# Performance work log

Measured on AMD Instinct MI355X. Metric: run time of the kernel, lower is better.

## Reference

```python
import math
import jax, jax.numpy as jnp
from jax import lax

D_MODEL = 1024
BATCH = 8
SEQ = 4096
DEPTH = 2

GRID_W = 64
CTX_LEN = 256
N_EVEN = (DEPTH + 1) // 2
N_ODD = DEPTH // 2
EPS = 1e-6

NA_HEADS = 8
NA_HEAD_DIM = 64
D_A = NA_HEADS * NA_HEAD_DIM
NA_WIN_H_MAX = 8
NA_WIN_W = 16
D_B = 512
CONV_WIDTH = 31
D_IN_AB = 3 * D_A + 2 * D_B
ML_HEADS = 8
ML_QK_DIM = 64
ML_V_DIM = 128
D_CQK = ML_HEADS * ML_QK_DIM
D_CV = ML_HEADS * ML_V_DIM
ML_SHORT_CONV = 5
ML_CHUNK = 128
D_IN_C = 2 * D_CQK + 2 * D_CV + 4 * ML_HEADS
ROPE_BASE = 10000.0
D_FF = ((math.ceil(8 * D_MODEL / 3) + 255) // 256) * 256


def rms_norm(x, g):
    xf = x.astype(jnp.float32)
    y = xf * lax.rsqrt(jnp.mean(xf * xf, axis=-1, keepdims=True) + EPS)
    return (y * g.astype(jnp.float32)).astype(x.dtype)


def layer_norm(x, g, b):
    xf = x.astype(jnp.float32)
    mu = jnp.mean(xf, axis=-1, keepdims=True)
    var = jnp.mean(jnp.square(xf - mu), axis=-1, keepdims=True)
    y = (xf - mu) * lax.rsqrt(var + EPS)
    return (y * g.astype(jnp.float32) + b.astype(jnp.float32)).astype(x.dtype)


def modulate(x, g, shift, scale):
    return rms_norm(x, g) * (1 + scale) + shift


def depthwise_conv(x, w, b):
    width = w.shape[0]
    pad = width // 2
    y = lax.conv_general_dilated(x, w[:, None, :].astype(x.dtype), window_strides=(1,),
                                 padding=[(pad, width - 1 - pad)],
                                 dimension_numbers=('NWC', 'WIO', 'NWC'),
                                 feature_group_count=x.shape[-1])
    return y + b


def rope_1d(xa, pos):
    nf = xa.shape[-1] // 2
    inv = ROPE_BASE ** (-jnp.arange(nf, dtype=jnp.float32) / nf)
    ang = pos.astype(jnp.float32)[:, None] * inv[None, :]
    cos = jnp.cos(ang)[None, :, None, :]
    sin = jnp.sin(ang)[None, :, None, :]
    x1 = xa[..., :nf].astype(jnp.float32)
    x2 = xa[..., nf:].astype(jnp.float32)
    return jnp.concatenate([x1 * cos - x2 * sin, x1 * sin + x2 * cos], axis=-1).astype(xa.dtype)


def axial_rope(x, row_pos, col_pos):
    half = x.shape[-1] // 2
    return jnp.concatenate([rope_1d(x[..., :half], row_pos), rope_1d(x[..., half:], col_pos)], axis=-1)


def swiglu(h, w_gate, w_up, w_down):
    return (jax.nn.silu(h @ w_gate) * (h @ w_up)) @ w_down


def neighbourhood_attention(q, k, v, k_ctx, v_ctx, rpb):
    B, T, H, dh = q.shape
    rows = T // GRID_W
    win_h = min(NA_WIN_H_MAX, rows)
    n_loc = win_h * NA_WIN_W
    qg = q.reshape(B, rows, GRID_W, H, dh)
    kg = k.reshape(B, rows, GRID_W, H, dh)
    vg = v.reshape(B, rows, GRID_W, H, dh)
    col = jnp.arange(GRID_W)
    c0 = jnp.clip(col - NA_WIN_W // 2, 0, GRID_W - NA_WIN_W)
    col_idx = c0[:, None] + jnp.arange(NA_WIN_W)[None, :]
    col_rel = col_idx - col[:, None] + (NA_WIN_W - 1)
    rpb_cols = rpb[:, :, col_rel]

    def row_block(r):
        r0 = jnp.clip(r - win_h // 2, 0, rows - win_h)
        q_r = lax.dynamic_index_in_dim(qg, r, axis=1, keepdims=False)
        k_rows = lax.dynamic_slice_in_dim(kg, r0, win_h, axis=1)
        v_rows = lax.dynamic_slice_in_dim(vg, r0, win_h, axis=1)
        k_win = k_rows[:, :, col_idx]
        v_win = v_rows[:, :, col_idx]
        s_loc = jnp.einsum('bchd,bacwhd->bhcaw', q_r, k_win).astype(jnp.float32)
        row_rel = r0 + jnp.arange(win_h) - r + (NA_WIN_H_MAX - 1)
        bias = jnp.take(rpb_cols, row_rel, axis=1).transpose(0, 2, 1, 3)
        s_loc = (s_loc + bias[None].astype(jnp.float32)).reshape(B, H, GRID_W, n_loc)
        s_ctx = jnp.einsum('bchd,bnhd->bhcn', q_r, k_ctx).astype(jnp.float32)
        p = jax.nn.softmax(jnp.concatenate([s_loc, s_ctx], axis=-1), axis=-1).astype(v.dtype)
        p_loc = p[..., :n_loc].reshape(B, H, GRID_W, win_h, NA_WIN_W)
        p_ctx = p[..., n_loc:]
        return (jnp.einsum('bhcaw,bacwhd->bchd', p_loc, v_win)
                + jnp.einsum('bhcn,bnhd->bchd', p_ctx, v_ctx))

    o = lax.map(row_block, jnp.arange(rows))
    return o.transpose(1, 0, 2, 3, 4).reshape(B, T, H * dh)


def na_conv_mixer(h_lat, h_ctx, w_in, q_g, k_g, rpb, conv_w, conv_b, ln_g, ln_b, w_out, ctx_out):
    def project(h):
        B, T, _ = h.shape
        q, k, v, u, gt = jnp.split(h @ w_in, [D_A, 2 * D_A, 3 * D_A, 3 * D_A + D_B], axis=-1)
        heads = lambda a: a.reshape(B, T, NA_HEADS, NA_HEAD_DIM)
        q = rms_norm(heads(q), q_g) * NA_HEAD_DIM ** -0.5
        k = rms_norm(heads(k), k_g)
        return q, k, heads(v), u * jax.nn.sigmoid(gt)

    def conv_module(glu):
        y = depthwise_conv(glu, conv_w, conv_b)
        return jax.nn.silu(layer_norm(y, ln_g, ln_b))

    qc, kc, vc, glu_c = project(h_ctx)
    ql, kl, vl, glu_l = project(h_lat)
    att_lat = neighbourhood_attention(ql, kl, vl, kc, vc, rpb)
    out_lat = jnp.concatenate([att_lat, conv_module(glu_l)], axis=-1) @ w_out
    out_ctx = None
    if ctx_out:
        B, N = qc.shape[:2]
        s = jnp.einsum('bnhd,bmhd->bhnm', qc, kc).astype(jnp.float32)
        p = jax.nn.softmax(s, axis=-1).astype(vc.dtype)
        att_c = jnp.einsum('bhnm,bmhd->bnhd', p, vc).reshape(B, N, D_A)
        out_ctx = jnp.concatenate([att_c, conv_module(glu_c)], axis=-1) @ w_out
    return out_lat, out_ctx


def mlstm_chunkwise(q, k, v, ig, lf, state, return_h):
    B, H, T, dk = q.shape
    L = min(ML_CHUNK, T)
    nc = T // L

    def chunks(a):
        a = a.astype(jnp.float32).reshape(a.shape[:2] + (nc, L) + a.shape[3:])
        return jnp.moveaxis(a, 2, 0)

    causal = jnp.tril(jnp.ones((L, L), dtype=bool))

    def step(carry, xs):
        S, n, m = carry
        qc, kc, vc, igc, lfc = xs
        b = jnp.cumsum(lfc, axis=-1)
        b_end = b[..., -1]
        w_end = b_end[..., None] - b + igc
        m_new = jnp.maximum(b_end + m, jnp.max(w_end, axis=-1))
        decay = jnp.exp(b_end + m - m_new)
        wk = jnp.exp(w_end - m_new[..., None])
        S_new = decay[..., None, None] * S + jnp.einsum('bhl,bhlk,bhlv->bhkv', wk, kc, vc)
        n_new = decay[..., None] * n + jnp.einsum('bhl,bhlk->bhk', wk, kc)
        if not return_h:
            return (S_new, n_new, m_new), None
        g = b + m[..., None]
        dmat = jnp.where(causal, b[..., :, None] - b[..., None, :] + igc[..., None, :], -jnp.inf)
        m_q = jnp.maximum(g, jnp.max(dmat, axis=-1))
        p = jnp.exp(dmat - m_q[..., None]) * jnp.einsum('bhik,bhjk->bhij', qc, kc)
        inter = jnp.exp(g - m_q)
        num = inter[..., None] * jnp.einsum('bhik,bhkv->bhiv', qc, S) + jnp.einsum('bhij,bhjv->bhiv', p, vc)
        den = inter * jnp.einsum('bhik,bhk->bhi', qc, n) + jnp.sum(p, axis=-1)
        h = num / jnp.maximum(jnp.abs(den), jnp.exp(-m_q))[..., None]
        return (S_new, n_new, m_new), h

    carry, h = lax.scan(step, state, (chunks(q), chunks(k), chunks(v), chunks(ig), chunks(lf)))
    if return_h:
        h = jnp.moveaxis(h, 0, 2).reshape(B, H, T, -1)
    return h, carry


def mlstm_mixer(h_lat, h_ctx, w_in, conv_w, conv_b, gate_b, norm_g, w_out, row_pos, col_pos, ctx_out):
    def project(h, use_rope):
        B, T, _ = h.shape
        qk, v, o, gates = jnp.split(h @ w_in, [2 * D_CQK, 2 * D_CQK + D_CV, 2 * D_CQK + 2 * D_CV], axis=-1)
        qk = jax.nn.silu(depthwise_conv(qk, conv_w, conv_b))
        q, k = jnp.split(qk, 2, axis=-1)
        q = q.reshape(B, T, ML_HEADS, ML_QK_DIM) * ML_QK_DIM ** -0.5
        k = k.reshape(B, T, ML_HEADS, ML_QK_DIM)
        if use_rope:
            q = axial_rope(q, row_pos, col_pos)
            k = axial_rope(k, row_pos, col_pos)
        v = v.reshape(B, T, ML_HEADS, ML_V_DIM)
        heads = lambda a: jnp.transpose(a, (0, 2, 1, 3))
        g = jnp.transpose(gates.astype(jnp.float32) + gate_b.astype(jnp.float32), (0, 2, 1))
        ig_f, ig_b, fg_f, fg_b = jnp.split(g, 4, axis=1)
        return (heads(q), heads(k), heads(v), o, ig_f, ig_b,
                jax.nn.log_sigmoid(fg_f), jax.nn.log_sigmoid(fg_b))

    rev = lambda a: jnp.flip(a, axis=2)
    qc, kc, vc, oc, igf_c, igb_c, lff_c, lfb_c = project(h_ctx, False)
    ql, kl, vl, ol, igf_l, igb_l, lff_l, lfb_l = project(h_lat, True)
    B, H = ql.shape[:2]
    zero = (jnp.zeros((B, H, ML_QK_DIM, ML_V_DIM), jnp.float32),
            jnp.zeros((B, H, ML_QK_DIM), jnp.float32),
            jnp.zeros((B, H), jnp.float32))
    hcf, st_f = mlstm_chunkwise(qc, kc, vc, igf_c, lff_c, zero, ctx_out)
    hcb, st_b = mlstm_chunkwise(rev(qc), rev(kc), rev(vc), rev(igb_c), rev(lfb_c), zero, ctx_out)
    hlf, _ = mlstm_chunkwise(ql, kl, vl, igf_l, lff_l, st_f, True)
    hlb, _ = mlstm_chunkwise(rev(ql), rev(kl), rev(vl), rev(igb_l), rev(lfb_l), st_b, True)

    def finish(h, o):
        Bh, Hh, T, dv = h.shape
        h = rms_norm(jnp.transpose(h, (0, 2, 1, 3)), norm_g.reshape(Hh, dv)).reshape(Bh, T, Hh * dv)
        return (h.astype(o.dtype) * jax.nn.sigmoid(o)) @ w_out

    out_lat = finish(hlf + rev(hlb), ol)
    out_ctx = finish(hcf + rev(hcb), oc) if ctx_out else None
    return out_lat, out_ctx


def setup_inputs(seed: int = 0) -> dict:
    key = jax.random.key(seed)
    ks = iter(jax.random.split(key, 40))
    nrm = lambda shape, s: jax.random.normal(next(ks), shape, jnp.float32) * s
    D = D_MODEL
    inp = {}
    inp['x'] = nrm((BATCH, SEQ, D), 1.0)
    inp['c'] = nrm((BATCH, D), 1.0)
    inp['ctx'] = nrm((BATCH, CTX_LEN, D), 1.0)
    inp['c_ctx'] = nrm((D,), 1.0)
    inp['ada_w'] = nrm((DEPTH, D, 6 * D), 0.5 * D ** -0.5)
    inp['ada_b'] = nrm((DEPTH, 6 * D), 0.02)
    inp['norm_mix_g'] = 1.0 + nrm((DEPTH, D), 0.02)
    inp['norm_ffn_g'] = 1.0 + nrm((DEPTH, D), 0.02)
    inp['ffn_w_gate'] = nrm((DEPTH, D, D_FF), D ** -0.5)
    inp['ffn_w_up'] = nrm((DEPTH, D, D_FF), D ** -0.5)
    inp['ffn_w_down'] = nrm((DEPTH, D_FF, D), D_FF ** -0.5)
    inp['ab_w_in'] = nrm((N_EVEN, D, D_IN_AB), D ** -0.5)
    inp['na_q_norm_g'] = 1.0 + nrm((N_EVEN, NA_HEAD_DIM), 0.02)
    inp['na_k_norm_g'] = 1.0 + nrm((N_EVEN, NA_HEAD_DIM), 0.02)
    inp['na_rpb'] = nrm((N_EVEN, NA_HEADS, 2 * NA_WIN_H_MAX - 1, 2 * NA_WIN_W - 1), 0.1)
    inp['conv_w'] = nrm((N_EVEN, CONV_WIDTH, D_B), CONV_WIDTH ** -0.5)
    inp['conv_b'] = nrm((N_EVEN, D_B), 0.02)
    inp['conv_ln_g'] = 1.0 + nrm((N_EVEN, D_B), 0.02)
    inp['conv_ln_b'] = nrm((N_EVEN, D_B), 0.02)
    inp['ab_w_out'] = nrm((N_EVEN, D_A + D_B, D), (D_A + D_B) ** -0.5)
    inp['ml_w_in'] = nrm((N_ODD, D, D_IN_C), D ** -0.5)
    inp['ml_conv_w'] = nrm((N_ODD, ML_SHORT_CONV, 2 * D_CQK), ML_SHORT_CONV ** -0.5)
    inp['ml_conv_b'] = nrm((N_ODD, 2 * D_CQK), 0.02)
# ... rest of the reference not shown
```

## Files before the change

kernel.hip:

```cpp
#include <hip/hip_runtime.h>
#include <hip/hip_cooperative_groups.h>
#include <cstdio>
#include <cstdint>
namespace cg = cooperative_groups;
#ifndef REPMASK
#define REPMASK 0
#endif

namespace pg8 {
#define PG8_LAS __attribute__((address_space(3)))
typedef unsigned short bf16_t;
typedef short bf16x8 __attribute__((ext_vector_type(8)));
typedef float f32x4 __attribute__((ext_vector_type(4)));
typedef unsigned u32x4 __attribute__((ext_vector_type(4)));
typedef unsigned u32x2 __attribute__((ext_vector_type(2)));
constexpr int BM = 256, BK = 64, HALF = 128, HTB = HALF * BK * 2  , STAGE_BYTES = 8 * HTB, NXCD = 8, WGM = 4;

__host__ __device__ __forceinline__ int lds_byte(int r, int c) { const int st = (r >> 4) * 2 + (c >> 5), rr = r & 15, cc = c & 31, ob = rr * 64 + cc * 2; return st * 1024 + (ob ^ (((ob >> 9) & 1) << 5)); }
__host__ __device__ __forceinline__ void stage_rc(int b, int& R, int& C) { const int st = b / 1024, sb = b % 1024, swz = sb ^ (((sb >> 9) & 1) << 5); R = (st >> 1) * 16 + swz / 64; C = (st & 1) * 32 + (swz % 64) / 2; }
__host__ __device__ __forceinline__ int perm32(int rho) { const int n = rho >> 4, i = rho & 15; return 8 * (i >> 2) + 4 * n + (i & 3); }

struct Unit { int pm, pn; };
struct Gemm { const bf16_t* A; const bf16_t* Bt; int M, N, K; };

struct StaticOrder {
    int nM, nN, nwg, G, c;
    __host__ __device__ void init(int M, int N, int G_, int c_) { nM = M / BM; nN = N / BM; nwg = nM * nN; G = G_; c = c_; }
    __host__ __device__ bool next(int i, Unit& u) const {
        const long L = (long)i * G + c; if (L >= nwg) return false;
        int wgid = (int)L; { const int q = nwg / NXCD, r = nwg % NXCD, xcd = wgid % NXCD, off = wgid / NXCD; wgid = (xcd < r ? xcd * (q + 1) : r * (q + 1) + (xcd - r) * q) + off; }
        const int nig = WGM * nN, gid = wgid / nig, fm = gid * WGM, gsz = (nM - fm) < WGM ? (nM - fm) : WGM;
        u.pm = fm + ((wgid % nig) % gsz); u.pn = (wgid % nig) / gsz; return true;
    }
    __device__ __forceinline__ void a_ready(const Unit&) const {}
    __device__ __forceinline__ void done(const Unit&) const {}
};


struct OneUnit { int pm, pn, valid;
    __device__ __forceinline__ bool next(int i, Unit& u) const { if (i != 0 || !valid) return false; u.pm = pm; u.pn = pn; return true; }
    __device__ __forceinline__ void a_ready(const Unit&) const {}
    __device__ __forceinline__ void done(const Unit&) const {} };
struct XcdPanels { int x, j, nb, P, PL, pm0, pmx, nN;
    __device__ __forceinline__ bool next(int i, Unit& u) const {
        const int t = i * nb + j; if (j < 0 || t >= P * nN) return false;
        int grp = t / (2 * nN), r = t - grp * 2 * nN; const int gsz = (P - 2 * grp) >= 2 ? 2 : 1;
        const int idx = 2 * grp + (gsz == 2 ? (r & 1) : 0); u.pn = gsz == 2 ? (r >> 1) : r;
        u.pm = idx < PL ? pm0 + x * PL + idx : pmx + x; return true; }
    __device__ __forceinline__ void a_ready(const Unit&) const {}
    __device__ __forceinline__ void done(const Unit&) const {} };

__device__ __forceinline__ unsigned cvt_pk_bf16(float lo, float hi) { unsigned r; asm volatile("v_cvt_pk_bf16_f32 %0, %1, %2" : "=v"(r) : "v"(lo), "v"(hi)); return r; }
__device__ __forceinline__ u32x4 pack8(const f32x4 v0, const f32x4 v1) { u32x4 w; w.x = cvt_pk_bf16(v0[0], v0[1]); w.y = cvt_pk_bf16(v0[2], v0[3]); w.z = cvt_pk_bf16(v1[0], v1[1]); w.w = cvt_pk_bf16(v1[2], v1[3]); return w; }
__device__ __forceinline__ float fast_sigmoid(float x) { return __builtin_amdgcn_rcpf(1.0f + __expf(-x)); }

struct EpiStore {
    static constexpr bool PERM = true, AFTER_DRAIN = false;
    bf16_t* O; int ldc;
    __device__ __forceinline__ void operator()(const f32x4 (&acc)[2][2][4][2], const Unit& u, int wr, int wc, int fr, int fq) const {
        const int row0 = u.pm * BM + wr * 64 + fr, col0 = u.pn * BM + wc * 32 + 8 * fq;
#pragma unroll
        for (int ai = 0; ai < 2; ++ai)
#pragma unroll
            for (int m = 0; m < 4; ++m) { bf16_t* rowp = O + (size_t)(row0 + ai * HALF + m * 16) * ldc + col0;
#pragma unroll
                for (int bj = 0; bj < 2; ++bj) *(u32x4*)(rowp + bj * HALF) = pack8(acc[ai][bj][m][0], acc[ai][bj][m][1]); }
    }
};
struct EpiResid {
    static constexpr bool PERM = true, AFTER_DRAIN = false;
    const bf16_t* res_lat; const bf16_t* res_ctx; const float* rgm; float* out; const float* gate;
    __device__ __forceinline__ void operator()(const f32x4 (&acc)[2][2][4][2], const Unit& u, int wr, int wc, int fr, int fq) const {
        const int base = u.pm * BM; const int bb = base < 32768 ? (base >> 12) : 8; const bf16_t* res = base < 32768 ? res_lat : res_ctx;
        const int row0 = base + wr * 64 + fr, col0 = u.pn * BM + wc * 32 + 8 * fq;
        f32x4 gv[2][2], rgv[2][2];
#pragma unroll
        for (int bj = 0; bj < 2; ++bj)
#pragma unroll
            for (int n = 0; n < 2; ++n) { gv[bj][n] = *(const f32x4*)(gate + (size_t)bb * 6144 + col0 + bj * HALF + 4 * n); rgv[bj][n] = *(const f32x4*)(rgm + (size_t)bb * 1024 + col0 + bj * HALF + 4 * n); }
#pragma unroll
        for (int ai = 0; ai < 2; ++ai)
#pragma unroll
            for (int m = 0; m < 4; ++m) { const size_t ro = (size_t)(row0 + ai * HALF + m * 16) * 1024 + col0;
#pragma unroll
                for (int bj = 0; bj < 2; ++bj)
#pragma unroll
                    for (int n = 0; n < 2; ++n) { const size_t ix = ro + bj * HALF + 4 * n; const u32x2 rw = *(const u32x2*)(res + ix);
                        const f32x4 r = {__builtin_bit_cast(float, rw.x << 16), __builtin_bit_cast(float, rw.x & 0xffff0000u), __builtin_bit_cast(float, rw.y << 16), __builtin_bit_cast(float, rw.y & 0xffff0000u)};
                        *(f32x4*)(out + ix) = r * rgv[bj][n] + gv[bj][n] * acc[ai][bj][m][n]; } }
    }
};
struct EpiSwiGLU {
    static constexpr bool PERM = true, AFTER_DRAIN = false;
    bf16_t* O; int ldc;
    __device__ __forceinline__ void operator()(const f32x4 (&acc)[2][2][4][2], const Unit& u, int wr, int wc, int fr, int fq) const {
        const int row0 = u.pm * BM + wr * 64 + fr, col0 = u.pn * HALF + wc * 32 + 8 * fq;
#pragma unroll
        for (int ai = 0; ai < 2; ++ai)
#pragma unroll
            for (int m = 0; m < 4; ++m) {
                f32x4 o[2];
#pragma unroll
                for (int n = 0; n < 2; ++n)
#pragma unroll
                    for (int e = 0; e < 4; ++e) { const float g = acc[ai][0][m][n][e], up = acc[ai][1][m][n][e]; o[n][e] = g * fast_sigmoid(g) * up; }
                *(u32x4*)(O + (size_t)(row0 + ai * HALF + m * 16) * ldc + col0) = pack8(o[0], o[1]);
            }
    }
};
struct EpiMlIn {
    static constexpr bool PERM = true, AFTER_DRAIN = false;
    bf16_t* O; float* gates; const float* gate_b;
    __device__ __forceinline__ void operator()(const f32x4 (&acc)[2][2][4][2], const Unit& u, int wr, int wc, int fr, int fq) const {
        const int row0 = u.pm * BM + wr * 64 + fr;
        if (u.pn < 12) {
            const int col0 = u.pn * BM + wc * 32 + 8 * fq;
#pragma unroll
            for (int ai = 0; ai < 2; ++ai)
#pragma unroll
// ... 175 lines not shown
            PG8_LDA(At, 1, 1); PG8_STAGE(PG8_SB(1, 0), b3, voffB); PG8_STAGE(PG8_SB(1, 1), b3 + hstep, voffB); PG8_STAGE(PG8_SA(1, 0), a3, voffA);
            PG8_WAIT_V(8); PG8_WAIT_L(0); PG8_BAR; PG8_MMA(1, 0, At, B0); PG8_MMA(1, 1, At, B1); PG8_BAR; PG8_SCHED;
            } else {
            PG8_LDB(B0, 0, 0); PG8_SCHED; PG8_LDA(At, 0, 0); PG8_STAGE(PG8_SA(1, 1), a1 + hstep, voffA);
            PG8_WAIT_L(8); PG8_BAR; PG8_WAIT_L(0); PG8_MMA(0, 0, At, B0); PG8_BAR; PG8_SCHED;
            PG8_LDB(B1, 0, 1); PG8_STAGE(PG8_SB(0, 0), b2, voffB);
            PG8_BAR; PG8_WAIT_L(0); PG8_MMA(0, 1, At, B1); PG8_BAR;
            PG8_LDA(At, 0, 1); PG8_STAGE(PG8_SA(0, 0), a2, voffA);
            PG8_BAR; PG8_WAIT_L(0); PG8_MMA(1, 0, At, B0); PG8_BAR; PG8_SCHED;
            PG8_STAGE(PG8_SB(0, 1), b2 + hstep, voffB);
            PG8_WAIT_V(6); PG8_BAR; PG8_MMA(1, 1, At, B1); PG8_BAR;
            PG8_LDB(B0, 1, 0); PG8_SCHED; PG8_LDA(At, 1, 0); PG8_STAGE(PG8_SA(0, 1), a2 + hstep, voffA);
            PG8_WAIT_L(8); PG8_BAR; PG8_WAIT_L(0); PG8_MMA(0, 0, At, B0); PG8_BAR; PG8_SCHED;
            PG8_LDB(B1, 1, 1); PG8_STAGE(PG8_SB(1, 0), b3, voffB);
            PG8_BAR; PG8_WAIT_L(0); PG8_MMA(0, 1, At, B1); PG8_BAR;
            PG8_LDA(At, 1, 1); PG8_STAGE(PG8_SA(1, 0), a3, voffA);
            PG8_BAR; PG8_WAIT_L(0); PG8_MMA(1, 0, At, B0); PG8_BAR; PG8_SCHED;
            PG8_STAGE(PG8_SB(1, 1), b3 + hstep, voffB);
            PG8_WAIT_V(6); PG8_BAR; PG8_MMA(1, 1, At, B1); PG8_BAR;
            }
        }
        if constexpr (ALIGN_EPI) { if (wr == 0) PG8_BAR; }
        if constexpr (!Epi::AFTER_DRAIN) { E(acc, cur, wr, wc, fr, fq); S.done(cur); }
        if (!has_next) break;
#pragma unroll
        for (int a = 0; a < 2; ++a)
#pragma unroll
            for (int b = 0; b < 2; ++b)
#pragma unroll
                for (int m = 0; m < 4; ++m)
#pragma unroll
                    for (int n = 0; n < 2; ++n) acc[a][b][m][n] = (f32x4){0.f, 0.f, 0.f, 0.f};
        cur = nxt; cA = nA; cB = nB; ++ui;
        if constexpr (ALIGN_EPI) { if (wr == 1) PG8_BAR; }
    }
    PG8_WAIT_V(0);
    if constexpr (!ALIGN_EPI) { if (wr == 0) PG8_BAR; }
    PG8_BAR;
    if constexpr (Epi::AFTER_DRAIN) { E.fused(acc, cur, wr, wc, fr, fq, lds, wid, lane); S.done(cur); }
#undef PG8_SA
#undef PG8_SB
#undef PG8_STAGE
#undef PG8_LDA
#undef PG8_LDB
#undef PG8_MMA
#undef PG8_WAIT_V
#undef PG8_WAIT_L
#undef PG8_BAR
#undef PG8_SCHED
}
}

constexpr int D = 1024, NB = 8, TL = 4096, NCTX = 256, MLAT = NB * TL, MCTX = NB * NCTX, MT = MLAT + MCTX;
constexpr int DFF = 2816, NAB = 2560, NML = 3104, NMLP = 3328, LDQ0 = 2560, LDQ1 = 3072;
constexpr int NTHR = 512, NWAVES = 8;
constexpr float EPS = 1e-6f;
constexpr size_t MiB = 1u << 20;
constexpr size_t WS_MOD = 0;
constexpr size_t WS_W_ABIN = 1 * MiB, WS_W_ABOUT = 6 * MiB, WS_W_GU0 = 8 * MiB, WS_W_GU1 = 19 * MiB, WS_W_DN0 = 30 * MiB, WS_W_DN1 = 36 * MiB, WS_W_MLIN = 42 * MiB, WS_W_MLOUT = 49 * MiB;
constexpr size_t WS_BUFA = 52 * MiB;
constexpr size_t WS_XS = 120 * MiB;
constexpr size_t WS_QKV = 256 * MiB;
constexpr size_t WS_GATES = 460 * MiB;
constexpr size_t WS_CTXQK = 466 * MiB;
constexpr size_t WS_NPREV = 471 * MiB;
constexpr size_t WS_MPREV = 473 * MiB;
constexpr size_t WS_RSS = 474 * MiB;
constexpr size_t WS_SHW = 475 * MiB;
constexpr size_t WS_GM = 476 * MiB;
constexpr size_t WS_END = 477 * MiB;
constexpr size_t WS_BAR = 512 * 1024;
constexpr size_t WS_BAR_BYTES = 16384;
constexpr int LDS_BYTES = 147456;
constexpr int LDS_XB_OFF = 131072 + 256;

#define LAS __attribute__((address_space(3)))
typedef unsigned short bf16;
typedef short bf16x8 __attribute__((ext_vector_type(8)));
typedef short s16x4 __attribute__((ext_vector_type(4)));
typedef float f32x4 __attribute__((ext_vector_type(4)));
typedef unsigned u32x4 __attribute__((ext_vector_type(4)));
typedef unsigned u32x2 __attribute__((ext_vector_type(2)));

__device__ __forceinline__ float bf2f(unsigned h) { return __builtin_bit_cast(float, h << 16); }
__device__ __forceinline__ float bflo(unsigned w) { return __builtin_bit_cast(float, w << 16); }
__device__ __forceinline__ float bfhi(unsigned w) { return __builtin_bit_cast(float, w & 0xffff0000u); }
__device__ __forceinline__ unsigned f2bf(float f) { unsigned u = __builtin_bit_cast(unsigned, f); return (u + 0x7fffu + ((u >> 16) & 1u)) >> 16; }
typedef float f32x2_t __attribute__((ext_vector_type(2))); typedef __bf16 bf16x2_t __attribute__((ext_vector_type(2)));
__device__ __forceinline__ unsigned pk2(float lo, float hi) { const f32x2_t v = {lo, hi}; const bf16x2_t b = __builtin_convertvector(v, bf16x2_t); return __builtin_bit_cast(unsigned, b); }
__device__ __forceinline__ float wave_sum(float v) {
#pragma unroll
    for (int o = 1; o < 64; o <<= 1) v += __shfl_xor(v, o);
    return v;
}
__device__ __forceinline__ float wave_max(float v) {
#pragma unroll
    for (int o = 1; o < 64; o <<= 1) v = fmaxf(v, __shfl_xor(v, o));
    return v;
}
__device__ __forceinline__ float fast_sig(float x) { return __builtin_amdgcn_rcpf(1.0f + __expf(-x)); }
__device__ __forceinline__ float silu_f(float x) { return x * __builtin_amdgcn_rcpf(1.0f + __expf(-x)); }
__device__ __forceinline__ void unpack8(const u32x4 w, float (&f)[8]) { f[0] = bflo(w.x); f[1] = bfhi(w.x); f[2] = bflo(w.y); f[3] = bfhi(w.y); f[4] = bflo(w.z); f[5] = bfhi(w.z); f[6] = bflo(w.w); f[7] = bfhi(w.w); }
__device__ __forceinline__ u32x4 pack8f(const float (&f)[8]) { u32x4 w; w.x = pk2(f[0], f[1]); w.y = pk2(f[2], f[3]); w.z = pk2(f[4], f[5]); w.w = pk2(f[6], f[7]); return w; }
typedef short v4i16_t __attribute__((ext_vector_type(4)));
__device__ __forceinline__ s16x4 trread(const LAS char* p) { return __builtin_bit_cast(s16x4, __builtin_amdgcn_ds_read_tr16_b64_v4i16((LAS v4i16_t*)p)); }
__device__ __forceinline__ bf16x8 cat44(const s16x4 a, const s16x4 b) { bf16x8 r; r[0] = a[0]; r[1] = a[1]; r[2] = a[2]; r[3] = a[3]; r[4] = b[0]; r[5] = b[1]; r[6] = b[2]; r[7] = b[3]; return r; }
#define MFMA16(a, b, c) __builtin_amdgcn_mfma_f32_16x16x32_bf16((a), (b), (c), 0, 0, 0)

struct Params {
    const float* in[26]; float* out; unsigned char* ws; int ph_lo, ph_hi; int rep, pad;
};

__device__ __forceinline__ void transpose_matrix(const float* W, int K, int N, bf16* WT, int kind, LAS float* scr, int gw, int NGW, int lane, int& start) {
    const int nblk = N / 32, items = nblk * (K / 64);
    int first = gw - start; if (first < 0) first += NGW;
    for (int it = first; it < items; it += NGW) {
        const int kb = it / nblk, nb = it % nblk, k0 = 64 * kb, n0 = 32 * nb;
        { const int kr = lane >> 3, nc = lane & 7; f32x4 v[8];
#pragma unroll
          for (int i = 0; i < 8; ++i) v[i] = *(const f32x4*)(W + (size_t)(k0 + 8 * i + kr) * N + n0 + 4 * nc);
#pragma unroll
          for (int i = 0; i < 8; ++i) { LAS float* sp = scr + (8 * i + kr) * 33 + 4 * nc; sp[0] = v[i][0]; sp[1] = v[i][1]; sp[2] = v[i][2]; sp[3] = v[i][3]; } }
        asm volatile("s_waitcnt lgkmcnt(0)" ::: "memory");
        const int drow0 = kind == 0 ? n0 : ((n0 >> 7) * 256 + (kind == 2 ? 128 : 0) + (n0 & 127));
        const int c = lane & 7;
#pragma unroll
        for (int j = 0; j < 4; ++j) { const int n = (lane >> 3) + 8 * j; const LAS float* s = scr + (8 * c) * 33 + n;
            u32x4 o; o.x = pk2(s[0 * 33], s[1 * 33]); o.y = pk2(s[2 * 33], s[3 * 33]); o.z = pk2(s[4 * 33], s[5 * 33]); o.w = pk2(s[6 * 33], s[7 * 33]);
            *(u32x4*)(WT + (size_t)(drow0 + n) * K + k0 + 8 * c) = o; }
        asm volatile("s_waitcnt lgkmcnt(0)" ::: "memory");
    }
    start = (start + items) % NGW;
}

__device__ __forceinline__ void phase_prologue(const Params& p, LAS unsigned char* lds, int tid, int lane, int wave) {
    unsigned char* ws = p.ws;
    const int gw = blockIdx.x * NWAVES + wave, NGW = gridDim.x * NWAVES;
    LAS float* scr = (LAS float*)(lds + wave * 8704);
    int start = 0;
    transpose_matrix(p.in[11], D, NAB, (bf16*)(ws + WS_W_ABIN), 0, scr, gw, NGW, lane, start);
    __syncthreads();
    LAS float* sv = (LAS float*)lds;
    LAS float* part = (LAS float*)(lds + 40960);
    for (int i = tid; i < 9 * 1024; i += NTHR) { const float c = i < 8192 ? p.in[1][i] : p.in[3][i - 8192]; sv[i] = silu_f(c); }
    __syncthreads();
    float* mod = (float*)(ws + WS_MOD);
    for (int item = blockIdx.x; item < 192; item += gridDim.x) {
        const int l = item / 96, cgp = item % 96, col = cgp * 64 + lane;
        const float* W = p.in[4] + (size_t)l * D * 6144 + col;
        float a[9];
#pragma unroll
        for (int b = 0; b < 9; ++b) a[b] = 0.f;
#pragma unroll 16
        for (int k = wave * 128; k < wave * 128 + 128; ++k) { const float wv = W[(size_t)k * 6144];
#pragma unroll
            for (int b = 0; b < 9; ++b) a[b] += sv[b * 1024 + k] * wv; }
#pragma unroll
        for (int b = 0; b < 9; ++b) part[(wave * 9 + b) * 64 + lane] = a[b];
        __syncthreads();
        for (int i = tid; i < 576; i += NTHR) { const int b = i >> 6, ln = i & 63; float s = 0.f;
#pragma unroll
            for (int w = 0; w < 8; ++w) s += part[(w * 9 + b) * 64 + ln];
            mod[(size_t)(l * 9 + b) * 6144 + cgp * 64 + ln] = s + p.in[5][l * 6144 + cgp * 64 + ln]; }
        __syncthreads();
    }
}


__device__ __forceinline__ void phase_aux(const Params& p, LAS unsigned char* lds, int tid, int lane, int wave) {
    unsigned char* ws = p.ws; const float* mod = (const float*)(ws + WS_MOD);
    const int gt = blockIdx.x * NTHR + tid, NGT = gridDim.x * NTHR;
    const int gw = blockIdx.x * NWAVES + wave, NGW = gridDim.x * NWAVES;
    float* rss = (float*)(ws + WS_RSS); for (int i = gt; i < 3 * MT; i += NGT) rss[i] = 0.f;
    float* gm = (float*)(ws + WS_GM);
    for (int i = gt; i < 3 * 9 * 1024; i += NGT) { const int s = i / 9216, r = i % 9216, bb = r >> 10, k = r & 1023;
        const float* ng = s == 1 ? p.in[6] + D : (s == 0 ? p.in[7] : p.in[7] + D); const int l = s == 0 ? 0 : 1; const int sc_off = s == 1 ? 1024 : 4096;
        const float gmv_ = ng[k] * (1.0f + mod[(size_t)(l * 9 + bb) * 6144 + sc_off + k]); gm[i] = gmv_; gm[3 * 9216 + i] = fabsf(gmv_) > 1e-30f ? 1.0f / gmv_ : 0.f; }
    __syncthreads();
}
__device__ __forceinline__ void shw_compute(const Params& p, int s, int rank, int nblk, LAS unsigned char* lds, int tid, int lane, int wave) {
    unsigned char* ws = p.ws; const float* mod = (const float*)(ws + WS_MOD);
    const int gw = rank * NWAVES + wave, NGW = nblk * NWAVES;
    LAS float* shl = (LAS float*)lds;
    float* shw = (float*)(ws + WS_SHW);
    const int l = s == 0 ? 0 : 1, sh_off = s == 1 ? 0 : 3072, N = s == 1 ? NMLP : 2 * DFF;
    const bf16* Wt = (const bf16*)(ws + (s == 0 ? WS_W_GU0 : (s == 1 ? WS_W_MLIN : WS_W_GU1)));
    float* dst = shw + (s == 0 ? 0 : (s == 1 ? 9 * 5632 : 9 * 5632 + 9 * 3328));
    __syncthreads();
    for (int i = tid; i < 9 * 1024; i += NTHR) shl[i] = mod[(size_t)(l * 9 + (i >> 10)) * 6144 + sh_off + (i & 1023)];
    __syncthreads();
    for (int n = gw; n < N; n += NGW) {
        float w[16]; { const u32x4* wp = (const u32x4*)(Wt + (size_t)n * D + lane * 16); float t8[8]; unpack8(wp[0], t8);
#pragma unroll
// ... 34 lines not shown
    __syncthreads();
}

__device__ __forceinline__ void phase_norm(const float* __restrict__ src_lat, const float* __restrict__ src_ctx, const float* __restrict__ g, const float* __restrict__ modl, int sh_off, int sc_off, int Mrows, bf16* __restrict__ H, int lane, int wave) {
    const int gw = blockIdx.x * NWAVES + wave, NGW = gridDim.x * NWAVES;
    f32x4 gv[4];
#pragma unroll
    for (int j = 0; j < 4; ++j) gv[j] = ((const f32x4*)g)[lane + 64 * j];
#pragma unroll 2
    for (int row = gw; row < Mrows; row += NGW) {
        const float* src = row < MLAT ? src_lat : src_ctx; const int bb = row < MLAT ? (row >> 12) : 8;
        const f32x4* xr = (const f32x4*)(src + (size_t)row * D) + lane;
        f32x4 v[4]; float ss = 0.f;
#pragma unroll
        for (int j = 0; j < 4; ++j) { v[j] = xr[64 * j]; ss += (v[j].x * v[j].x + v[j].y * v[j].y) + (v[j].z * v[j].z + v[j].w * v[j].w); }
        const float rstd = rsqrtf(wave_sum(ss) * (1.f / D) + EPS);
        const f32x4* sc = (const f32x4*)(modl + (size_t)bb * 6144 + sc_off) + lane; const f32x4* sh = (const f32x4*)(modl + (size_t)bb * 6144 + sh_off) + lane;
        u32x2* o = (u32x2*)(H + (size_t)row * D) + lane;
#pragma unroll
        for (int j = 0; j < 4; ++j) { const f32x4 y = v[j] * rstd * gv[j] * (sc[64 * j] + 1.0f) + sh[64 * j]; u32x2 w; w.x = pk2(y.x, y.y); w.y = pk2(y.z, y.w); o[64 * j] = w; }
    }
}

__device__ __forceinline__ void phase_qknorm(bf16* QKV, const float* qg, const float* kg, int lane, int wave) {
    const int gw = blockIdx.x * NWAVES + wave, NGW = gridDim.x * NWAVES;
    float gq[8], gk[8];
#pragma unroll
    for (int e = 0; e < 8; ++e) { gq[e] = qg[(lane & 7) * 8 + e] * 0.125f; gk[e] = kg[(lane & 7) * 8 + e]; }
    for (int item = gw; item < MT * 2; item += NGW) {
        const int row = item >> 1, half = item & 1;
        u32x4* ptr = (u32x4*)(QKV + (size_t)row * LDQ0 + half * 512) + lane;
        float f[8]; unpack8(*ptr, f);
        float ss = 0.f;
#pragma unroll
        for (int e = 0; e < 8; ++e) ss += f[e] * f[e];
        ss += __shfl_xor(ss, 1); ss += __shfl_xor(ss, 2); ss += __shfl_xor(ss, 4);
        const float rstd = rsqrtf(ss * (1.f / 64.f) + EPS);
#pragma unroll
        for (int e = 0; e < 8; ++e) f[e] = f[e] * rstd * (half ? gk[e] : gq[e]);
        *ptr = pack8f(f);
    }
}

__device__ __forceinline__ void phase_conv(const bf16* QKV, const float* cw, const float* cb, const float* lng, const float* lnb, bf16* ATT, LAS unsigned char* lds, int tid, int lane, int wave) {
    LAS unsigned short* glu = (LAS unsigned short*)lds;
    LAS float* ybuf = (LAS float*)(lds + 65536);
    float w[31];
#pragma unroll
    for (int i = 0; i < 31; ++i) w[i] = cw[i * 512 + tid];
    const float bias = cb[tid];
    float lg[8], lb[8];
#pragma unroll
    for (int e = 0; e < 8; ++e) { lg[e] = lng[lane * 8 + e]; lb[e] = lnb[lane * 8 + e]; }
    u32x4 ru[8], rgt[8];
#define CONV_LOAD(it_) do { int sb_, sl_, t0_; if ((it_) < 1024) { sb_ = ((it_) >> 7) * TL; sl_ = TL; t0_ = ((it_) & 127) * 32; } else { const int j_ = (it_) - 1024; sb_ = MLAT + (j_ >> 3) * NCTX; sl_ = NCTX; t0_ = (j_ & 7) * 32; } \
        _Pragma("unroll") for (int ps_ = 0; ps_ < 8; ++ps_) { const int i_ = ps_ * 8 + (tid >> 6); const int t_ = t0_ - 15 + i_; ru[ps_] = (u32x4){0u, 0u, 0u, 0u}; rgt[ps_] = ru[ps_]; \
            if (i_ < 62 && t_ >= 0 && t_ < sl_) { const bf16* rp_ = QKV + (size_t)(sb_ + t_) * LDQ0 + 1536 + lane * 8; ru[ps_] = *(const u32x4*)rp_; rgt[ps_] = *(const u32x4*)(rp_ + 512); } } } while (0)
    if ((int)blockIdx.x < 1088) CONV_LOAD((int)blockIdx.x);
    for (int it = blockIdx.x; it < 1088; it += gridDim.x) {
        int seq_base, t0;
        if (it < 1024) { seq_base = (it >> 7) * TL; t0 = (it & 127) * 32; } else { const int j = it - 1024; seq_base = MLAT + (j >> 3) * NCTX; t0 = (j & 7) * 32; }
#pragma unroll
        for (int ps = 0; ps < 8; ++ps) { const int i = ps * 8 + (tid >> 6);
            if (i < 62) { float u[8], gt[8]; unpack8(ru[ps], u); unpack8(rgt[ps], gt);
#pragma unroll
                for (int e = 0; e < 8; ++e) u[e] = u[e] * __builtin_amdgcn_rcpf(1.0f + __expf(-gt[e]));
                *(LAS u32x4*)(glu + i * 512 + lane * 8) = pack8f(u); } }
        if (it + (int)gridDim.x < 1088) CONV_LOAD(it + (int)gridDim.x);
        __syncthreads();
        for (int tg = 0; tg < 4; ++tg) {
            float v[38];
#pragma unroll
            for (int j = 0; j < 38; ++j) v[j] = bf2f(glu[(tg * 8 + j) * 512 + tid]);
#pragma unroll
            for (int t = 0; t < 8; ++t) { float a = bias;
#pragma unroll
                for (int k = 0; k < 31; ++k) a += v[t + k] * w[k];
                ybuf[(tg * 8 + t) * 512 + tid] = a; }
        }
        __syncthreads();
#pragma unroll
        for (int q = 0; q < 4; ++q) { const int t = wave * 4 + q; const LAS f32x4* yp = (const LAS f32x4*)(ybuf + t * 512 + lane * 8);
            const f32x4 a = yp[0], b = yp[1]; float f[8] = {a.x, a.y, a.z, a.w, b.x, b.y, b.z, b.w};
            float s = 0.f;
#pragma unroll
            for (int e = 0; e < 8; ++e) s += f[e];
            const float mu = wave_sum(s) * (1.f / 512.f); float s2 = 0.f;
#pragma unroll
            for (int e = 0; e < 8; ++e) { f[e] -= mu; s2 += f[e] * f[e]; }
            const float rstd = rsqrtf(wave_sum(s2) * (1.f / 512.f) + EPS);
#pragma unroll
            for (int e = 0; e < 8; ++e) f[e] = silu_f(f[e] * rstd * lg[e] + lb[e]);
            *(u32x4*)(ATT + (size_t)(seq_base + t0 + t) * D + 512 + lane * 8) = pack8f(f); }
    }
    __syncthreads();
}

constexpr int AVS = 144;
template <int NQR>
__device__ __forceinline__ void attn_wave(const bf16* QKV, int tq0, int h, int krlo, int nkr, int tkloc0, int tkctx0, const LAS float* rpbh, int rbase, int qc0, int kc0, bf16* ATT, LAS char* vl, int lane, const LAS float* gqk) {
    const int fr = lane & 15, g = lane >> 4, q4 = (lane & 15) >> 2, p4 = lane & 3;
    bf16x8 qf[NQR][2]; f32x4 oacc[NQR][4]; float lrun[NQR]; int r0q[NQR];
    const float sref = __builtin_bit_cast(float, __builtin_amdgcn_readfirstlane(__builtin_bit_cast(int, gqk[64])));
#pragma unroll
    for (int qr = 0; qr < NQR; ++qr) {
        const bf16* qp = QKV + (size_t)(tq0 + 64 * qr + fr) * LDQ0 + h * 64 + 8 * g;
        { float a8[8], b8[8]; unpack8(*(const u32x4*)qp, a8); unpack8(*(const u32x4*)(qp + 32), b8); float ss = 0.f;
#pragma unroll
          for (int e = 0; e < 8; ++e) ss += a8[e] * a8[e] + b8[e] * b8[e];
          ss += __shfl_xor(ss, 16); ss += __shfl_xor(ss, 32); const float rq = rsqrtf(ss * (1.f / 64.f) + EPS);
#pragma unroll
          for (int e = 0; e < 8; ++e) { a8[e] *= rq * gqk[8 * g + e]; b8[e] *= rq * gqk[32 + 8 * g + e]; }
          qf[qr][0] = __builtin_bit_cast(bf16x8, pack8f(a8)); qf[qr][1] = __builtin_bit_cast(bf16x8, pack8f(b8)); }
#pragma unroll
        for (int c = 0; c < 4; ++c) oacc[qr][c] = (f32x4){0.f, 0.f, 0.f, 0.f};
        lrun[qr] = 0.f; r0q[qr] = min(max(rbase + qr - 4, 0), 56);
    }
    const int ns = nkr + 8;
    const int qcol = qc0 + fr; const int lo = min(max(qcol - 8, 0), 48);
    bf16x8 kf[4]; u32x4 vv[4];
// ... 406 lines not shown
        unsigned* bar = b.bar;
        __builtin_amdgcn_s_waitcnt(0);
        unsigned nloc = b.st[0], nx = b.st[1];
        if (nloc == 0u) { xcd_barrier_complete(bar, b.x, nloc, nx); b.st[0] = nloc; b.st[1] = nx; }
        const unsigned old = xb_add(&bar[XB_XSUB(b.x)], 1u);
        const unsigned gen = old / nloc;
        if (old + 1u == (gen + 1u) * nloc) {
            __builtin_amdgcn_fence(__ATOMIC_RELEASE, "agent");
            asm volatile("s_waitcnt vmcnt(0)" ::: "memory");
            const unsigned og = xb_add(&bar[XB_TOP], 1u);
            const unsigned tg = og / nx;
            if (og + 1u == (tg + 1u) * nx) xb_add(&bar[XB_TOPGEN], 1u);
            else XB_SPIN(xb_ld(&bar[XB_TOPGEN]) == tg, bar);
            __builtin_amdgcn_fence(__ATOMIC_ACQUIRE, "agent");
            xb_add(&bar[XB_XGEN(b.x)], 1u);
            asm volatile("s_waitcnt vmcnt(0)" ::: "memory");
        } else {
            XB_SPIN(xb_ld(&bar[XB_XGEN(b.x)]) == gen, bar);
            __builtin_amdgcn_fence(__ATOMIC_ACQUIRE, "agent");
            asm volatile("s_waitcnt vmcnt(0)" ::: "memory");
        }
    }
    __syncthreads();
}

__global__ void __launch_bounds__(NTHR) fwd_megakernel(Params p) {
    extern __shared__ __attribute__((aligned(16))) unsigned char lds_raw[];
    LAS unsigned char* lds = (LAS unsigned char*)lds_raw;
    cg::grid_group grid = cg::this_grid();
    const int tid = threadIdx.x, lane = tid & 63, wave = __builtin_amdgcn_readfirstlane(tid >> 6);
    unsigned char* ws = p.ws;
    float* mod = (float*)(ws + WS_MOD);
    bf16* BUFA = (bf16*)(ws + WS_BUFA); bf16* XSA = (bf16*)(ws + WS_XS); bf16* XSB = (bf16*)(ws + WS_XS + 68 * MiB);     bf16* QKV = (bf16*)(ws + WS_QKV);
    float* GATES = (float*)(ws + WS_GATES); bf16* CTXQK = (bf16*)(ws + WS_CTXQK); float* NPREV = (float*)(ws + WS_NPREV); float* MPREV = (float*)(ws + WS_MPREV);
    bf16* QKP = (bf16*)p.out;
    bf16* SPREV = (bf16*)((unsigned char*)p.out + 64 * MiB);
    const float* x_in = p.in[0]; const float* ctx_in = p.in[2] - (size_t)MLAT * D;
    const int lo = p.ph_lo, hi = p.ph_hi;
    if (tid < 4) ((LAS unsigned*)(lds + LDS_XB_OFF))[tid] = 0u;
    __syncthreads();
    const XcdBarrier xbar = xcd_barrier_post((unsigned*)(ws + WS_BAR), (volatile LAS unsigned*)(lds + LDS_XB_OFF));
    const int G = gridDim.x, bx = blockIdx.x;
#define RUN(k) (lo <= (k) && (k) < hi)
#define NREP(k) ((((REPMASK) >> (k)) & 1) ? 2 : 1)
#define SIDE(units) const int ex_ = (units) % G; const bool idle_ = ex_ == 0 || bx >= ex_; const int rank_ = ex_ == 0 ? bx : bx - ex_, nblk_ = ex_ == 0 ? G : G - ex_;
#define SYNC(k) do { if (RUN(k) && (k) + 1 < hi) { if (hi > 1000) grid.sync(); else xcd_barrier(xbar); } } while (0)

    if (RUN(0)) for (int rp = 0; rp < NREP(0); ++rp) phase_prologue(p, lds, tid, lane, wave);
    SYNC(0);
    float* RSS = (float*)(ws + WS_RSS); const float* SHW = (const float*)(ws + WS_SHW); const float* GM = (const float*)(ws + WS_GM); const float* GMI = GM + 3 * 9216;
    bf16* AOUT = (bf16*)p.out;
    if (RUN(1)) { phase_aux(p, lds, tid, lane, wave); phase_norm(x_in, ctx_in, p.in[6], mod, 0, 1024, MT, BUFA, lane, wave); }
    SYNC(1);
    if (RUN(2)) { pg8::Gemm g{BUFA, (const bf16*)(ws + WS_W_ABIN), MT, NAB, D}; pg8::StaticOrder S; S.init(MT, NAB, G, bx); pg8::EpiStore E{QKV, LDQ0};
        pg8::gemm_phase<pg8::EpiStore, pg8::StaticOrder, true, true>(lds, g, S, E);
        SIDE((MT / 256) * (NAB / 256)); if (idle_) side_weights(p, 0, rank_, nblk_, lds, tid, lane, wave); }
    SYNC(2);
    if (RUN(4)) { shw_compute(p, 0, bx, G, lds, tid, lane, wave);
        for (int rp = 0; rp < NREP(20); ++rp) phase_conv(QKV, p.in[15], p.in[16], p.in[17], p.in[18], BUFA, lds, tid, lane, wave);
        for (int rp = 0; rp < NREP(4); ++rp) phase_attn(QKV, p.in[14], p.in[12], p.in[13], BUFA, lds, lane, wave); }
    SYNC(4);
    if (RUN(5)) { pg8::Gemm g{BUFA, (const bf16*)(ws + WS_W_ABOUT), MT, D, D}; pg8::StaticOrder S; S.init(MT, D, G, bx); pg8::EpiResid2<false> E{x_in, ctx_in, nullptr, mod + 2048, GM, AOUT, RSS};
        pg8::gemm_phase<pg8::EpiResid2<false>, pg8::StaticOrder, true, true>(lds, g, S, E);
        SIDE((MT / 256) * (D / 256)); if (idle_) { side_weights(p, 1, rank_, nblk_, lds, tid, lane, wave); side_weights(p, 2, rank_, nblk_, lds, tid, lane, wave); } }
    SYNC(5);
    if (RUN(7)) { pg8::Gemm g{AOUT, (const bf16*)(ws + WS_W_GU0), MT, 2 * DFF, D}; pg8::StaticOrder S; S.init(MT, 2 * DFF, G, bx); pg8::EpiSwiGLU2 E{QKV, DFF, RSS, SHW, 2 * DFF};
        pg8::gemm_phase<pg8::EpiSwiGLU2, pg8::StaticOrder, true, true>(lds, g, S, E);
        SIDE((MT / 256) * (2 * DFF / 256)); if (idle_) shw_compute(p, 1, rank_, nblk_, lds, tid, lane, wave); }
    SYNC(7);
    const float* mod1 = mod + 9 * 6144;
    if (G == 256) {
        if (RUN(8)) { pg8::Gemm g{QKV, (const bf16*)(ws + WS_W_DN0), MT, D, DFF}; pg8::StaticOrder S; S.init(MLAT, D, G, bx); pg8::EpiResid2<true> E{AOUT, AOUT, GMI, mod + 5120, GM + 9216, XSB, RSS + MT};
            pg8::gemm_phase<pg8::EpiResid2<true>, pg8::StaticOrder, true, true>(lds, g, S, E); }
        SYNC(8);
        if (RUN(9)) {
            if (bx < 32) { pg8::Gemm g{QKV, (const bf16*)(ws + WS_W_DN0), MT, D, DFF}; pg8::OneUnit S{128 + (bx >> 2), bx & 3, 1}; pg8::EpiResid2<true> E{AOUT, AOUT, GMI, mod + 5120, GM + 9216, XSB, RSS + MT};
                pg8::gemm_phase<pg8::EpiResid2<true>, pg8::OneUnit, true, true>(lds, g, S, E); }
            else { pg8::Gemm g{XSB, (const bf16*)(ws + WS_W_MLIN), MT, NMLP, D}; pg8::XcdPanels S{(bx - 32) & 7, (bx - 32) >> 3, 28, 8, 8, 0, 0, NMLP / 256};
                pg8::EpiMlIn2 E{QKV, GATES, p.in[23], RSS + MT, SHW + 9 * 5632};
                pg8::gemm_phase<pg8::EpiMlIn2, pg8::XcdPanels, true, true>(lds, g, S, E); }
        }
        SYNC(9);
        if (RUN(10)) { pg8::Gemm g{XSB, (const bf16*)(ws + WS_W_MLIN), MT, NMLP, D}; pg8::XcdPanels S{bx & 7, bx >> 3, 32, 9, 8, 64, 128, NMLP / 256};
            pg8::EpiMlIn2 E{QKV, GATES, p.in[23], RSS + MT, SHW + 9 * 5632};
            pg8::gemm_phase<pg8::EpiMlIn2, pg8::XcdPanels, true, true>(lds, g, S, E); }
        SYNC(10);
    } else {
    if (RUN(8)) { pg8::Gemm g{QKV, (const bf16*)(ws + WS_W_DN0), MT, D, DFF}; pg8::StaticOrder S; S.init(MT, D, G, bx); pg8::EpiResid2<true> E{AOUT, AOUT, GMI, mod + 5120, GM + 9216, XSB, RSS + MT};
        pg8::gemm_phase<pg8::EpiResid2<true>, pg8::StaticOrder, true, true>(lds, g, S, E); }
    SYNC(8);
    if (RUN(10)) { pg8::Gemm g{XSB, (const bf16*)(ws + WS_W_MLIN), MT, NMLP, D}; pg8::StaticOrder S; S.init(MT, NMLP, G, bx); pg8::EpiMlIn2 E{QKV, GATES, p.in[23], RSS + MT, SHW + 9 * 5632};
        pg8::gemm_phase<pg8::EpiMlIn2, pg8::StaticOrder, true, true>(lds, g, S, E); }
    SYNC(10);
    }
    if (RUN(11)) shw_compute(p, 2, bx, G, lds, tid, lane, wave);
    if (RUN(11)) for (int rp = 0; rp < NREP(11); ++rp) phase_mlprep(QKV, p.in[21], p.in[22], QKP, CTXQK, lane, wave);
    SYNC(11);
    if (RUN(12)) for (int rp = 0; rp < NREP(12); ++rp) phase_mlscan(QKV, QKP, CTXQK, GATES, SPREV, NPREV, MPREV, lds, tid, lane, wave);
    SYNC(12);
    if (RUN(13)) for (int rp = 0; rp < NREP(13); ++rp) phase_mlout(QKV, QKP, GATES, SPREV, NPREV, MPREV, p.in[24], BUFA, lds, tid, lane, wave);
    SYNC(13);
    if (RUN(14)) { pg8::Gemm g{BUFA, (const bf16*)(ws + WS_W_MLOUT), MLAT, D, D}; pg8::StaticOrder S; S.init(MLAT, D, G, bx); pg8::EpiResid2<true> E{XSB, XSB, GMI + 9216, mod1 + 2048, GM + 2 * 9216, XSA, RSS + 2 * MT};
        pg8::gemm_phase<pg8::EpiResid2<true>, pg8::StaticOrder, true, true>(lds, g, S, E); }
    SYNC(14);
    if (RUN(16)) { pg8::Gemm g{XSA, (const bf16*)(ws + WS_W_GU1), MLAT, 2 * DFF, D}; pg8::StaticOrder S; S.init(MLAT, 2 * DFF, G, bx); pg8::EpiSwiGLU2 E{QKV, DFF, RSS + 2 * MT, SHW + 9 * 5632 + 9 * 3328, 2 * DFF};
        pg8::gemm_phase<pg8::EpiSwiGLU2, pg8::StaticOrder, true, true>(lds, g, S, E); }
    SYNC(16);
    if (RUN(17)) { pg8::Gemm g{QKV, (const bf16*)(ws + WS_W_DN1), MLAT, D, DFF}; pg8::StaticOrder S; S.init(MLAT, D, G, bx); pg8::EpiResid E{XSA, XSA, GMI + 2 * 9216, p.out, mod1 + 5120};
// ... 27 lines not shown
```

Measured before the change: 2.139 ms.

## Fuse conv-branch GLU gating into input-projection GEMM epilogue

The AB input-projection weight transpose now interleaves the conv-branch value and gate columns per 128-column tile. The GEMM epilogue for those tiles then computes u*sigmoid(gate) directly and stores only the gated result, which narrows the QKV buffer stride from 2560 to 2048. The conv phase then loads a single pre-gated vector instead of two and skips the sigmoid math. This cuts global write and read traffic for the gate half. The cost is a branch in the epilogue and a more complex column mapping in the transpose, and any other reader that assumes the old LDQ0 layout would break.

Result: no change. 2.128 ms (-0.5%).

```diff
diff --git a/kernel.hip b/kernel.hip
--- a/kernel.hip
+++ b/kernel.hip
@@ -65,6 +65,33 @@
             for (int m = 0; m < 4; ++m) { bf16_t* rowp = O + (size_t)(row0 + ai * HALF + m * 16) * ldc + col0;
 #pragma unroll
                 for (int bj = 0; bj < 2; ++bj) *(u32x4*)(rowp + bj * HALF) = pack8(acc[ai][bj][m][0], acc[ai][bj][m][1]); }
+    }
+};
+struct EpiStoreGLU {
+    static constexpr bool PERM = true, AFTER_DRAIN = false;
+    bf16_t* O; int ldc;
+    __device__ __forceinline__ void operator()(const f32x4 (&acc)[2][2][4][2], const Unit& u, int wr, int wc, int fr, int fq) const {
+        const int row0 = u.pm * BM + wr * 64 + fr;
+        if (u.pn < 6) {
+            const int col0 = u.pn * BM + wc * 32 + 8 * fq;
+#pragma unroll
+            for (int ai = 0; ai < 2; ++ai)
+#pragma unroll
+                for (int m = 0; m < 4; ++m) { bf16_t* rowp = O + (size_t)(row0 + ai * HALF + m * 16) * ldc + col0;
+#pragma unroll
+                    for (int bj = 0; bj < 2; ++bj) *(u32x4*)(rowp + bj * HALF) = pack8(acc[ai][bj][m][0], acc[ai][bj][m][1]); }
+        } else {
+            const int col0 = 1536 + (u.pn - 6) * HALF + wc * 32 + 8 * fq;
+#pragma unroll
+            for (int ai = 0; ai < 2; ++ai)
+#pragma unroll
+                for (int m = 0; m < 4; ++m) { f32x4 o[2];
+#pragma unroll
+                    for (int n = 0; n < 2; ++n)
+#pragma unroll
+                        for (int e = 0; e < 4; ++e) o[n][e] = acc[ai][0][m][n][e] * fast_sigmoid(acc[ai][1][m][n][e]);
+                    *(u32x4*)(O + (size_t)(row0 + ai * HALF + m * 16) * ldc + col0) = pack8(o[0], o[1]); }
+        }
     }
 };
 struct EpiResid {
@@ -346,7 +373,7 @@
 }
 
 constexpr int D = 1024, NB = 8, TL = 4096, NCTX = 256, MLAT = NB * TL, MCTX = NB * NCTX, MT = MLAT + MCTX;
-constexpr int DFF = 2816, NAB = 2560, NML = 3104, NMLP = 3328, LDQ0 = 2560, LDQ1 = 3072;
+constexpr int DFF = 2816, NAB = 2560, NML = 3104, NMLP = 3328, LDQ0 = 2048, LDQ1 = 3072;
 constexpr int NTHR = 512, NWAVES = 8;
 constexpr float EPS = 1e-6f;
 constexpr size_t MiB = 1u << 20;
@@ -416,7 +443,8 @@
 #pragma unroll
           for (int i = 0; i < 8; ++i) { LAS float* sp = scr + (8 * i + kr) * 33 + 4 * nc; sp[0] = v[i][0]; sp[1] = v[i][1]; sp[2] = v[i][2]; sp[3] = v[i][3]; } }
         asm volatile("s_waitcnt lgkmcnt(0)" ::: "memory");
-        const int drow0 = kind == 0 ? n0 : ((n0 >> 7) * 256 + (kind == 2 ? 128 : 0) + (n0 & 127));
+        const int drow0 = kind == 0 ? n0 : (kind == 3 ? (n0 < 1536 ? n0 : (n0 < 2048 ? 1536 + ((n0 - 1536) >> 7) * 256 + ((n0 - 1536) & 127) : 1536 + ((n0 - 2048) >> 7) * 256 + 128 + ((n0 - 2048) & 127)))
+                                                  : ((n0 >> 7) * 256 + (kind == 2 ? 128 : 0) + (n0 & 127)));
         const int c = lane & 7;
 #pragma unroll
         for (int j = 0; j < 4; ++j) { const int n = (lane >> 3) + 8 * j; const LAS float* s = scr + (8 * c) * 33 + n;
@@ -432,7 +460,7 @@
     const int gw = blockIdx.x * NWAVES + wave, NGW = gridDim.x * NWAVES;
     LAS float* scr = (LAS float*)(lds + wave * 8704);
     int start = 0;
-    transpose_matrix(p.in[11], D, NAB, (bf16*)(ws + WS_W_ABIN), 0, scr, gw, NGW, lane, start);
+    transpose_matrix(p.in[11], D, NAB, (bf16*)(ws + WS_W_ABIN), 3, scr, gw, NGW, lane, start);
     __syncthreads();
     LAS float* sv = (LAS float*)lds;
     LAS float* part = (LAS float*)(lds + 40960);
@@ -573,20 +601,16 @@
     float lg[8], lb[8];
 #pragma unroll
     for (int e = 0; e < 8; ++e) { lg[e] = lng[lane * 8 + e]; lb[e] = lnb[lane * 8 + e]; }
-    u32x4 ru[8], rgt[8];
+    u32x4 ru[8];
 #define CONV_LOAD(it_) do { int sb_, sl_, t0_; if ((it_) < 1024) { sb_ = ((it_) >> 7) * TL; sl_ = TL; t0_ = ((it_) & 127) * 32; } else { const int j_ = (it_) - 1024; sb_ = MLAT + (j_ >> 3) * NCTX; sl_ = NCTX; t0_ = (j_ & 7) * 32; } \
-        _Pragma("unroll") for (int ps_ = 0; ps_ < 8; ++ps_) { const int i_ = ps_ * 8 + (tid >> 6); const int t_ = t0_ - 15 + i_; ru[ps_] = (u32x4){0u, 0u, 0u, 0u}; rgt[ps_] = ru[ps_]; \
-            if (i_ < 62 && t_ >= 0 && t_ < sl_) { const bf16* rp_ = QKV + (size_t)(sb_ + t_) * LDQ0 + 1536 + lane * 8; ru[ps_] = *(const u32x4*)rp_; rgt[ps_] = *(const u32x4*)(rp_ + 512); } } } while (0)
+        _Pragma("unroll") for (int ps_ = 0; ps_ < 8; ++ps_) { const int i_ = ps_ * 8 + (tid >> 6); const int t_ = t0_ - 15 + i_; ru[ps_] = (u32x4){0u, 0u, 0u, 0u}; \
+            if (i_ < 62 && t_ >= 0 && t_ < sl_) ru[ps_] = *(const u32x4*)(QKV + (size_t)(sb_ + t_) * LDQ0 + 1536 + lane * 8); } } while (0)
     if ((int)blockIdx.x < 1088) CONV_LOAD((int)blockIdx.x);
     for (int it = blockIdx.x; it < 1088; it += gridDim.x) {
         int seq_base, t0;
         if (it < 1024) { seq_base = (it >> 7) * TL; t0 = (it & 127) * 32; } else { const int j = it - 1024; seq_base = MLAT + (j >> 3) * NCTX; t0 = (j & 7) * 32; }
 #pragma unroll
-        for (int ps = 0; ps < 8; ++ps) { const int i = ps * 8 + (tid >> 6);
-            if (i < 62) { float u[8], gt[8]; unpack8(ru[ps], u); unpack8(rgt[ps], gt);
-#pragma unroll
-                for (int e = 0; e < 8; ++e) u[e] = u[e] * __builtin_amdgcn_rcpf(1.0f + __expf(-gt[e]));
-                *(LAS u32x4*)(glu + i * 512 + lane * 8) = pack8f(u); } }
+        for (int ps = 0; ps < 8; ++ps) { const int i = ps * 8 + (tid >> 6); if (i < 62) *(LAS u32x4*)(glu + i * 512 + lane * 8) = ru[ps]; }
         if (it + (int)gridDim.x < 1088) CONV_LOAD(it + (int)gridDim.x);
         __syncthreads();
         for (int tg = 0; tg < 4; ++tg) {
@@ -1099,8 +1123,8 @@
     bf16* AOUT = (bf16*)p.out;
     if (RUN(1)) { phase_aux(p, lds, tid, lane, wave); phase_norm(x_in, ctx_in, p.in[6], mod, 0, 1024, MT, BUFA, lane, wave); }
     SYNC(1);
-    if (RUN(2)) { pg8::Gemm g{BUFA, (const bf16*)(ws + WS_W_ABIN), MT, NAB, D}; pg8::StaticOrder S; S.init(MT, NAB, G, bx); pg8::EpiStore E{QKV, LDQ0};
-        pg8::gemm_phase<pg8::EpiStore, pg8::StaticOrder, true, true>(lds, g, S, E);
+    if (RUN(2)) { pg8::Gemm g{BUFA, (const bf16*)(ws + WS_W_ABIN), MT, NAB, D}; pg8::StaticOrder S; S.init(MT, NAB, G, bx); pg8::EpiStoreGLU E{QKV, LDQ0};
+        pg8::gemm_phase<pg8::EpiStoreGLU, pg8::StaticOrder, true, true>(lds, g, S, E);
         SIDE((MT / 256) * (NAB / 256)); if (idle_) side_weights(p, 0, rank_, nblk_, lds, tid, lane, wave); }
     SYNC(2);
     if (RUN(4)) { shw_compute(p, 0, bx, G, lds, tid, lane, wave);
```
